# Performance work log

Measured on AMD Instinct MI355X. Metric: run time of the kernel, lower is better.

The kernel has to match this reference:

```python
"""Hybrid decoder trunk: DEPTH layers, each with three parallel causal token mixers and a dense SwiGLU channel mixer.

Per layer:
  h = RMSNorm(x); one combined input projection h @ w_in gives the columns of all mixers plus three branch gates.
  A: multi-scale causal mean pooling (windows 2/4/8/16 over four channel groups) minus the token, per-group linear map, per-channel scale.
  B: stick-breaking attention (no softmax, no positions, strictly causal), swept in 128-query blocks.
  C: HGRN2 gated linear recurrence with state expansion (chunkwise scan), per-layer forget lower bound, head RMSNorm and swish output gate.
  Each branch is projected to D_MODEL, merged by per-channel sigmoid gates, then one output projection and a residual add.
  Then RMSNorm + SwiGLU FFN + residual, then a per-layer input embedding p[i] projected to D_MODEL, gated by sigmoid(RMSNorm(x) @ W) and added.
Final RMSNorm.

Inputs:  x (BATCH, SEQ, D_MODEL) float32, p (DEPTH, BATCH, SEQ, 256) float32, stacked per-layer weights.
Output:  (BATCH, SEQ, D_MODEL).
"""
import jax, jax.numpy as jnp
from jax import lax
import numpy as np

D_MODEL = 2048
BATCH = 4
SEQ = 2048
DEPTH = 2

POOL_WIDTH = D_MODEL // 4
POOL_WINDOWS = (2, 4, 8, 16)
POOL_GROUPS = len(POOL_WINDOWS)
POOL_GROUP_DIM = POOL_WIDTH // POOL_GROUPS
SB_HEAD_DIM = 128
SB_WIDTH = D_MODEL // 2
SB_HEADS = SB_WIDTH // SB_HEAD_DIM
Q_BLOCK = 128
HG_HEAD_DIM = 128
HG_WIDTH = D_MODEL // 4
HG_HEADS = HG_WIDTH // HG_HEAD_DIM
HG_CHUNK = 64
LB_FLOOR = 1e-20
N_BRANCH = 3
D_FF = -(-8 * D_MODEL // (3 * 256)) * 256
PLE_DIM = 256
EPS = 1e-6

IN_SPLITS = (POOL_WIDTH, SB_WIDTH, SB_WIDTH, SB_WIDTH,
             HG_WIDTH, HG_WIDTH, HG_WIDTH, HG_WIDTH, N_BRANCH * D_MODEL)
IN_COLS = sum(IN_SPLITS)


def rms_norm(x, g):
    xf = x.astype(jnp.float32)
    y = xf * lax.rsqrt(jnp.mean(xf * xf, axis=-1, keepdims=True) + EPS)
    return (y * g.astype(jnp.float32)).astype(x.dtype)


def pool_mixer(u, w_group, scale):
    """u (B,S,POOL_WIDTH) -> (B,S,POOL_WIDTH). Trailing-window means via cumulative sums."""
    B, S, _ = u.shape
    ug = u.reshape(B, S, POOL_GROUPS, POOL_GROUP_DIM).astype(jnp.float32)
    c = jnp.cumsum(ug, axis=1)
    pos = jnp.arange(S)
    means = []
    for gi, w in enumerate(POOL_WINDOWS):
        cp = jnp.pad(c[:, :, gi], ((0, 0), (w, 0), (0, 0)))
        win_sum = cp[:, w:w + S] - cp[:, :S]
        cnt = jnp.minimum(pos + 1, w).astype(jnp.float32)
        means.append(win_sum / cnt[None, :, None])
    mean = jnp.stack(means, axis=2)
    mixed = (mean - ug).astype(u.dtype)
    y = jnp.einsum('bsgc,gcd->bsgd', mixed, w_group)
    return y.reshape(B, S, POOL_WIDTH) * scale


def stick_breaking_attention(q, k, v):
    """q,k,v (B,H,S,Dh). A[t,s] = beta_ts * prod_{s<j<t}(1-beta_tj), s<t, beta = sigmoid(q.k/sqrt(d))."""
    S = q.shape[2]
    scale = SB_HEAD_DIM ** -0.5
    outs = []
    for blk in range(S // Q_BLOCK):
        q0 = blk * Q_BLOCK
        kend = q0 + Q_BLOCK
        qb = q[:, :, q0:kend]
        kb = k[:, :, :kend]
        vb = v[:, :, :kend]
        z = jnp.einsum('bhtd,bhsd->bhts', qb, kb).astype(jnp.float32) * scale
        tpos = q0 + jnp.arange(Q_BLOCK)
        spos = jnp.arange(kend)
        mask = spos[None, :] < tpos[:, None]
        log_1mb = jnp.where(mask, jax.nn.log_sigmoid(-z), 0.0)
        later = lax.cumsum(log_1mb, axis=3, reverse=True) - log_1mb
        a = jnp.where(mask, jnp.exp(jax.nn.log_sigmoid(z) + later), 0.0)
        outs.append(jnp.einsum('bhts,bhsd->bhtd', a.astype(v.dtype), vb))
    return jnp.concatenate(outs, axis=2)


def hgrn2_recurrence(q, k, v, log_f):
    """S_t = diag(f_t) S_{t-1} + k_t v_t^T (k = 1-f), o_t = S_t^T q_t. Inputs (B,H,S,D) float32."""
    B, H, S, Dk = q.shape
    Dv = v.shape[-1]
    n = S // HG_CHUNK

    def to_chunks(a):
        return a.reshape(B, H, n, HG_CHUNK, a.shape[-1]).transpose(2, 0, 1, 3, 4)

    qc, kc, vc, fc = to_chunks(q), to_chunks(k), to_chunks(v), to_chunks(log_f)
    causal = jnp.tril(jnp.ones((HG_CHUNK, HG_CHUNK), dtype=bool))[:, :, None]

    def step(state, inp):
        qi, ki, vi, fi = inp
        b = jnp.cumsum(fi, axis=2)
        o_inter = jnp.einsum('bhtk,bhkv->bhtv', qi * jnp.exp(b), state)
        diff = b[:, :, :, None, :] - b[:, :, None, :, :]
        decay = jnp.where(causal, jnp.exp(jnp.minimum(diff, 0.0)), 0.0)
        scores = jnp.einsum('bhtk,bhsk,bhtsk->bhts', qi, ki, decay)
        o_intra = jnp.einsum('bhts,bhsv->bhtv', scores, vi)
        b_last = b[:, :, -1:, :]
        k_dec = ki * jnp.exp(b_last - b)
        new_state = state * jnp.exp(b_last[:, :, 0, :, None]) + jnp.einsum('bhsk,bhsv->bhkv', k_dec, vi)
        return new_state, o_inter + o_intra

    state0 = jnp.zeros((B, H, Dk, Dv), jnp.float32)
    _, ys = lax.scan(step, state0, (qc, kc, vc, fc))
    return ys.transpose(1, 2, 0, 3, 4).reshape(B, H, S, Dv)


def setup_inputs(seed: int = 0) -> dict:
    key = jax.random.key(seed)
    ks = jax.random.split(key, 20)
    f32 = jnp.float32

    def dense(k, shape, fan_in):
        return jax.random.normal(k, shape, f32) * (fan_in ** -0.5)

    def gain(k, shape):
        return 1.0 + 0.02 * jax.random.normal(k, shape, f32)

    return {
        "x": jax.random.normal(ks[0], (BATCH, SEQ, D_MODEL), f32),
        "p": jax.random.normal(ks[1], (DEPTH, BATCH, SEQ, PLE_DIM), f32),
        "norm_mix": gain(ks[2], (DEPTH, D_MODEL)),
        "w_in": dense(ks[3], (DEPTH, D_MODEL, IN_COLS), D_MODEL),
        "pool_w": dense(ks[4], (DEPTH, POOL_GROUPS, POOL_GROUP_DIM, POOL_GROUP_DIM), POOL_GROUP_DIM),
        "pool_scale": gain(ks[5], (DEPTH, POOL_WIDTH)),
        "hg_lb": 0.1 * jax.random.normal(ks[6], (DEPTH, HG_WIDTH), f32),
        "hg_norm": gain(ks[7], (DEPTH, HG_WIDTH)),
        "w_br_pool": dense(ks[8], (DEPTH, POOL_WIDTH, D_MODEL), POOL_WIDTH),
        "w_br_sb": dense(ks[9], (DEPTH, SB_WIDTH, D_MODEL), SB_WIDTH),
        "w_br_hg": dense(ks[10], (DEPTH, HG_WIDTH, D_MODEL), HG_WIDTH),
        "w_out": dense(ks[11], (DEPTH, D_MODEL, D_MODEL), D_MODEL),
        "norm_ffn": gain(ks[12], (DEPTH, D_MODEL)),
        "w_gate_up": dense(ks[13], (DEPTH, D_MODEL, 2 * D_FF), D_MODEL),
        "w_down": dense(ks[14], (DEPTH, D_FF, D_MODEL), D_FF),
        "norm_ple": gain(ks[15], (DEPTH, D_MODEL)),
        "w_ple_gate": dense(ks[16], (DEPTH, D_MODEL, D_MODEL), D_MODEL),
        "w_ple_proj": dense(ks[17], (DEPTH, PLE_DIM, D_MODEL), PLE_DIM),
        "norm_final": gain(ks[18], (D_MODEL,)),
    }


def reference(x, p, norm_mix, w_in, pool_w, pool_scale, hg_lb, hg_norm, w_br_pool, w_br_sb, w_br_hg,
              w_out, norm_ffn, w_gate_up, w_down, norm_ple, w_ple_gate, w_ple_proj, norm_final):
    B, S, _ = x.shape
    split_points = [int(c) for c in np.cumsum(IN_SPLITS)[:-1]]

    def heads(t, n):
        return t.reshape(B, S, n, -1).transpose(0, 2, 1, 3)

    def merge(t):
        return t.transpose(0, 2, 1, 3).reshape(B, S, -1)

    lb_sm = jax.nn.softmax(hg_lb.astype(jnp.float32), axis=0)
    lower_bounds = jnp.cumsum(lb_sm, axis=0) - lb_sm[0:1]

    for i in range(DEPTH):
        h = rms_norm(x, norm_mix[i])
        proj = h @ w_in[i]
        u_pool, sq, sk, sv, zf, hv, hq, og, gl = jnp.split(proj, split_points, axis=-1)

        y_pool = pool_mixer(u_pool, pool_w[i], pool_scale[i])

        y_sb = merge(stick_breaking_attention(heads(sq, SB_HEADS), heads(sk, SB_HEADS), heads(sv, SB_HEADS)))

        lb = jnp.clip(lower_bounds[i], 0.0, 1.0)
        zf32 = zf.astype(jnp.float32)
        log_f = jnp.logaddexp(jnp.log(jnp.maximum(lb, LB_FLOOR)),
                              jnp.log1p(-jnp.minimum(lb, 1.0 - 1e-6)) + jax.nn.log_sigmoid(zf32))
        k_in = (1.0 - lb) * jax.nn.sigmoid(-zf32)
        q_hg = jax.nn.silu(hq.astype(jnp.float32))
        o = hgrn2_recurrence(heads(q_hg, HG_HEADS), heads(k_in, HG_HEADS),
                             heads(hv.astype(jnp.float32), HG_HEADS), heads(log_f, HG_HEADS))
        o = o * lax.rsqrt(jnp.mean(o * o, axis=-1, keepdims=True) + EPS)
        y_hg = (merge(o) * hg_norm[i].astype(jnp.float32) * jax.nn.silu(og.astype(jnp.float32))).astype(x.dtype)

        gates = jax.nn.sigmoid(gl).reshape(B, S, N_BRANCH, D_MODEL)
        mixed = (gates[:, :, 0] * (y_pool @ w_br_pool[i])
                 + gates[:, :, 1] * (y_sb @ w_br_sb[i])
                 + gates[:, :, 2] * (y_hg @ w_br_hg[i]))
        x = x + mixed @ w_out[i]

        h = rms_norm(x, norm_ffn[i])
        g_ff, u_ff = jnp.split(h @ w_gate_up[i], 2, axis=-1)
        x = x + (jax.nn.silu(g_ff) * u_ff) @ w_down[i]

        ple_gate = jax.nn.sigmoid(rms_norm(x, norm_ple[i]) @ w_ple_gate[i])
        x = x + ple_gate * (p[i] @ w_ple_proj[i])

    return rms_norm(x, norm_final)
```

## Files before the change

### kernel.hip

```cpp
#include <hip/hip_runtime.h>
#include <hip/hip_cooperative_groups.h>
#include <cstdio>
#include <cstdint>
namespace cg = cooperative_groups;

#ifndef PHMASK
#define PHMASK 0xFFFF
#endif
#ifndef REP_MASK
#define REP_MASK 0
#endif
#ifndef EXTRA_SYNCS
#define EXTRA_SYNCS 0
#endif
#ifndef CHAIN_TWICE
#define CHAIN_TWICE 0
#endif
#ifndef MK_MULTI
#define MK_MULTI 0
#endif

typedef unsigned short bf16_t;
typedef short bf16x8 __attribute__((ext_vector_type(8)));
typedef short s16x4 __attribute__((ext_vector_type(4)));
// ... 83 lines not shown
                for (int n = 0; n < 2; ++n) acc[a][b][m][n] = (f32x4){0.f, 0.f, 0.f, 0.f};
    bf16x8 At[4][2], B0[2][2], B1[2][2];
    const char* cA = (const char*)g.A + (size_t)cur.pm * tstepA + (size_t)PG8_KOFS(cur) * 2; const char* cB = (const char*)g.Bt + (size_t)cur.pn * tstepB + (size_t)PG8_KOFS(cur) * 2;
    PG8_STAGE(PG8_SB(0, 0), cB, offB); PG8_STAGE(PG8_SB(0, 1), cB + hstepB, offB); PG8_STAGE(PG8_SA(0, 0), cA, offA); PG8_STAGE(PG8_SA(0, 1), cA + hstepA, offA);
    if (wr == 1) PG8_BAR;
    PG8_WAIT_V(2); PG8_BAR;
    PG8_STAGE(PG8_SB(1, 0), cB + kstep, offB); PG8_STAGE(PG8_SA(1, 0), cA + kstep, offA); PG8_STAGE(PG8_SB(1, 1), cB + hstepB + kstep, offB);
    PG8_WAIT_V(6); PG8_BAR;
    for (;;) {
        const bool has_next = S.next(ui + 1, nxt);
        const char* nA = has_next ? (const char*)g.A + (size_t)nxt.pm * tstepA + (size_t)PG8_KOFS(nxt) * 2 : cA;
        const char* nB = has_next ? (const char*)g.Bt + (size_t)nxt.pn * tstepB + (size_t)PG8_KOFS(nxt) * 2 : cB;
        const int nt = PG8_NT(cur);
        for (int t = 0; t < nt; t += 2) {
            const bool last = (t == nt - 2);
            const char* a1 = cA + (size_t)(t + 1) * kstep;
            const char* a2 = last ? nA : cA + (size_t)(t + 2) * kstep; const char* b2 = last ? nB : cB + (size_t)(t + 2) * kstep;
            const char* a3 = a2 + kstep; const char* b3 = b2 + kstep;
            PG8_LDB(B0, 0, 0); PG8_LDB(B1, 0, 1); PG8_SCHED; PG8_LDA(At, 0, 0); PG8_STAGE(PG8_SA(1, 1), a1 + hstepA, offA);
            PG8_WAIT_V(8); PG8_WAIT_L(0); PG8_BAR; PG8_MMA(0, 0, At, B0); PG8_MMA(0, 1, At, B1); PG8_BAR; PG8_SCHED;
            PG8_LDA(At, 0, 1); PG8_STAGE(PG8_SB(0, 0), b2, offB); PG8_STAGE(PG8_SB(0, 1), b2 + hstepB, offB); PG8_STAGE(PG8_SA(0, 0), a2, offA);
            PG8_WAIT_V(8); PG8_WAIT_L(0); PG8_BAR; PG8_MMA(1, 0, At, B0); PG8_MMA(1, 1, At, B1); PG8_BAR; PG8_SCHED;
            PG8_LDB(B0, 1, 0); PG8_LDB(B1, 1, 1); PG8_SCHED; PG8_LDA(At, 1, 0); PG8_STAGE(PG8_SA(0, 1), a2 + hstepA, offA);
            PG8_WAIT_V(8); PG8_WAIT_L(0); PG8_BAR; PG8_MMA(0, 0, At, B0); PG8_MMA(0, 1, At, B1); PG8_BAR; PG8_SCHED;
            PG8_LDA(At, 1, 1); PG8_STAGE(PG8_SB(1, 0), b3, offB); PG8_STAGE(PG8_SB(1, 1), b3 + hstepB, offB); PG8_STAGE(PG8_SA(1, 0), a3, offA);
            PG8_WAIT_V(8); PG8_WAIT_L(0); PG8_BAR; PG8_MMA(1, 0, At, B0); PG8_MMA(1, 1, At, B1); PG8_BAR; PG8_SCHED;
        }
        if (wr == 0) PG8_BAR;
        const bool keep = E(acc, cur, wr, wc, fr, fq);
        if (!has_next) break;
        if (!keep) {
#pragma unroll
        for (int a = 0; a < 2; ++a)
#pragma unroll
            for (int b = 0; b < 2; ++b)
#pragma unroll
                for (int m = 0; m < 4; ++m)
#pragma unroll
                    for (int n = 0; n < 2; ++n) acc[a][b][m][n] = (f32x4){0.f, 0.f, 0.f, 0.f};
        }
        cur = nxt; cA = nA; cB = nB; ++ui;
        if (wr == 1) PG8_BAR;
    }
    PG8_WAIT_V(0);
    PG8_BAR;
#undef PG8_SA
#undef PG8_SB
#undef PG8_STAGE
#undef PG8_LDA
#undef PG8_LDB
#undef PG8_MMA
#undef PG8_WAIT_V
#undef PG8_WAIT_L
#undef PG8_BAR
#undef PG8_SCHED
#undef PG8_KOFS
#undef PG8_NT
}
}

constexpr size_t MiB = 1u << 20;
constexpr size_t WS_CTL = 0;
constexpr size_t WS_W0 = 1 * MiB;
constexpr size_t WL_IN = 0, WL_BR = 46 * MiB, WL_OUT = 54 * MiB, WL_GU = 62 * MiB, WL_DN = 106 * MiB, WL_PG = 128 * MiB, WL_PP = 136 * MiB, WL_SIZE = 137 * MiB;
constexpr size_t WS_H = WS_W0 + 2 * WL_SIZE;
constexpr size_t WS_X = WS_H + 32 * MiB;
constexpr size_t WS_U = WS_X + 64 * MiB;
constexpr size_t WS_SQ = WS_U + 16 * MiB;
constexpr size_t WS_SK = WS_SQ + 16 * MiB;
constexpr size_t WS_VT = WS_SK + 16 * MiB;
constexpr size_t WS_ZF = WS_VT + 16 * MiB;
constexpr size_t WS_HV = WS_ZF + 16 * MiB;
constexpr size_t WS_HQ = WS_HV + 8 * MiB;
constexpr size_t WS_OG = WS_HQ + 16 * MiB;
constexpr size_t WS_GT = WS_OG + 8 * MiB;
constexpr size_t WS_ACT = WS_GT;
constexpr size_t WS_Y = WS_GT + 96 * MiB;
constexpr size_t WS_MIX = WS_Y + 32 * MiB;
constexpr size_t WS_PB = WS_MIX + 32 * MiB;
constexpr size_t WS_HVT = WS_PB + 8 * MiB;
constexpr size_t WS_HDEC = WS_HVT + 8 * MiB;
constexpr size_t WS_HB = WS_HDEC + 1 * MiB;
constexpr size_t WS_PPB = WS_HB + 32 * MiB;
constexpr size_t WS_END = WS_PPB + 32 * MiB;
constexpr size_t WS_HOI = WS_MIX;
constexpr size_t WS_HQD = WS_MIX + 16 * MiB;
constexpr size_t WS_HKD = WS_MIX + 24 * MiB;
constexpr size_t CTL_SS = 65536;
constexpr size_t CTL_ZERO = CTL_SS + 7 * TT * 4;

constexpr int LDS_PSUM_OFF = 132096;
typedef f32x4 AccT[2][2][4][2];
#define EPI_LOOP_BEGIN  const int row0_ = u.pm * 256 + wr * 64 + fr; \
    _Pragma("unroll") for (int ai = 0; ai < 2; ++ai) _Pragma("unroll") for (int m = 0; m < 4; ++m) { const int row = row0_ + ai * 128 + m * 16; \
    _Pragma("unroll") for (int bj = 0; bj < 2; ++bj) { const int col = u.pn * 256 + bj * 128 + wc * 32 + 8 * fq; f32x4 v0 = acc[ai][bj][m][0], v1 = acc[ai][bj][m][1];
#define EPI_LOOP_END }}
__device__ __forceinline__ float rstd_of(float ss) { return __builtin_amdgcn_rsqf(ss * (1.0f / DM) + EPS); }
__device__ __forceinline__ float rstd_row(const float* SSP, int row) { const f32x4 a = *(const f32x4*)(SSP + (size_t)row * 8), b = *(const f32x4*)(SSP + (size_t)row * 8 + 4);
    return rstd_of(((a[0] + a[1]) + (a[2] + a[3])) + ((b[0] + b[1]) + (b[2] + b[3]))); }
__device__ __forceinline__ void ps_write(int rit, int wc, float sq) {
    extern __shared__ __attribute__((aligned(16))) unsigned char lds_e_[];
    ((float*)(lds_e_ + LDS_PSUM_OFF))[rit * 4 + wc] = sq;
}
__device__ __forceinline__ void ps_finish(float* SSP, const pg8::Unit& u, int wr, int wc, int fr, int fq) {
    extern __shared__ __attribute__((aligned(16))) unsigned char lds_e_[];
    const float* PS = (const float*)(lds_e_ + LDS_PSUM_OFF);
    asm volatile("s_waitcnt lgkmcnt(0)" ::: "memory"); __builtin_amdgcn_s_barrier(); asm volatile("" ::: "memory");
    const int t_ = (wr * 4 + wc) * 64 + fq * 16 + fr;
    if (t_ < 256) { const f32x4 p = *(const f32x4*)(PS + t_ * 4); SSP[(size_t)(u.pm * 256 + t_) * 8 + u.pn] = (p[0] + p[1]) + (p[2] + p[3]); }
}
__device__ __forceinline__ void load_rstd4(const float* SSP, int row0, float (&rs)[4]) {
    f32x4 pa[4], pb[4];
#pragma unroll
    for (int m = 0; m < 4; ++m) { const float* p = SSP + (size_t)(row0 + m * 16) * 8; pa[m] = *(const f32x4*)p; pb[m] = *(const f32x4*)(p + 4); }
#pragma unroll
    for (int m = 0; m < 4; ++m) rs[m] = rstd_of(((pa[m][0] + pa[m][1]) + (pa[m][2] + pa[m][3])) + ((pb[m][0] + pb[m][1]) + (pb[m][2] + pb[m][3])));
    __builtin_amdgcn_sched_barrier(0);
}
#define EPI_LOOP_END_R }}}
#define EPI_LOOP_BEGIN_R(SSP)  const int row0_ = u.pm * 256 + wr * 64 + fr; \
    _Pragma("unroll") for (int ai = 0; ai < 2; ++ai) { float rs4_[4]; load_rstd4((SSP), row0_ + ai * 128, rs4_); \
    _Pragma("unroll") for (int m = 0; m < 4; ++m) { const int row = row0_ + ai * 128 + m * 16; const float rs_ = rs4_[m]; \
    _Pragma("unroll") for (int bj = 0; bj < 2; ++bj) { const int col = u.pn * 256 + bj * 128 + wc * 32 + 8 * fq; f32x4 v0 = acc[ai][bj][m][0] * rs_, v1 = acc[ai][bj][m][1] * rs_;

__device__ __forceinline__ u32x4 pack8v(f32x4 v0, f32x4 v1) { u32x4 w; w.x = cvt_pk_bf16(v0[0], v0[1]); w.y = cvt_pk_bf16(v0[2], v0[3]); w.z = cvt_pk_bf16(v1[0], v1[1]); w.w = cvt_pk_bf16(v1[2], v1[3]); return w; }

struct EpiIn {
    unsigned char* ws; int ssofs;
    __device__ __forceinline__ bool operator()(AccT& acc, const pg8::Unit& u, int wr, int wc, int fr, int fq) const {
        float* U = (float*)(ws + WS_U); bf16_t* SQ = (bf16_t*)(ws + WS_SQ); bf16_t* SK = (bf16_t*)(ws + WS_SK); bf16_t* VT = (bf16_t*)(ws + WS_VT); float* ZF = (float*)(ws + WS_ZF);
        bf16_t* HV = (bf16_t*)(ws + WS_HV); float* HQ = (float*)(ws + WS_HQ); bf16_t* OG = (bf16_t*)(ws + WS_OG); bf16_t* GT = (bf16_t*)(ws + WS_GT);
        const float* SS = (const float*)(ws + WS_X) + (size_t)ssofs * 8; const float qscale = 0.08838834764831845f * 1.4426950408889634f;
        const int colt = u.pn * 256;
        if (colt < 512) {
            EPI_LOOP_BEGIN_R(SS) float* p = U + (size_t)row * 512 + col; *(f32x4*)p = v0; *(f32x4*)(p + 4) = v1; EPI_LOOP_END_R
        } else if (colt < 1536) {
            const float s = qscale;
            EPI_LOOP_BEGIN_R(SS) *(u32x4*)(SQ + (size_t)row * 1024 + (col - 512)) = pack8v(v0 * s, v1 * s); EPI_LOOP_END_R
        } else if (colt < 2560) {
            EPI_LOOP_BEGIN_R(SS) *(u32x4*)(SK + (size_t)row * 1024 + (col - 1536)) = pack8v(v0, v1); EPI_LOOP_END_R
        } else if (colt < 3584) {
            EPI_LOOP_BEGIN_R(SS) const int cc = col - 2560, hh = cc >> 7, d = cc & 127, b = row >> 11, s = row & 2047;
                bf16_t* p = VT + (((size_t)(b * 8 + hh) * 128 + d) << 11) + s; const u32x4 w = pack8v(v0, v1);
                p[0] = (bf16_t)(w.x & 0xffff); p[2048] = (bf16_t)(w.x >> 16); p[2 * 2048] = (bf16_t)(w.y & 0xffff); p[3 * 2048] = (bf16_t)(w.y >> 16);
                p[4 * 2048] = (bf16_t)(w.z & 0xffff); p[5 * 2048] = (bf16_t)(w.z >> 16); p[6 * 2048] = (bf16_t)(w.w & 0xffff); p[7 * 2048] = (bf16_t)(w.w >> 16); EPI_LOOP_END_R
        } else if (colt < 4096) {
            EPI_LOOP_BEGIN_R(SS) float* p = ZF + (size_t)row * 512 + (col - 3584); *(f32x4*)p = v0; *(f32x4*)(p + 4) = v1; EPI_LOOP_END_R
        } else if (colt < 4608) {
            EPI_LOOP_BEGIN_R(SS) *(u32x4*)(HV + (size_t)row * 512 + (col - 4096)) = pack8v(v0, v1); EPI_LOOP_END_R
        } else if (colt < 5120) {
            EPI_LOOP_BEGIN_R(SS)
#pragma unroll
                for (int j = 0; j < 4; ++j) { v0[j] = v0[j] * sigmoidf_(v0[j]); v1[j] = v1[j] * sigmoidf_(v1[j]); }
                float* p = HQ + (size_t)row * 512 + (col - 4608); *(f32x4*)p = v0; *(f32x4*)(p + 4) = v1; EPI_LOOP_END_R
        } else if (colt < 5632) {
            EPI_LOOP_BEGIN_R(SS)
#pragma unroll
                for (int j = 0; j < 4; ++j) { v0[j] = v0[j] * sigmoidf_(v0[j]); v1[j] = v1[j] * sigmoidf_(v1[j]); }
                *(u32x4*)(OG + (size_t)row * 512 + (col - 5120)) = pack8v(v0, v1); EPI_LOOP_END_R
        } else {
            EPI_LOOP_BEGIN_R(SS)
#pragma unroll
                for (int j = 0; j < 4; ++j) { v0[j] = sigmoidf_(v0[j]); v1[j] = sigmoidf_(v1[j]); }
                *(u32x4*)(GT + (size_t)row * 6144 + (col - 5632)) = pack8v(v0, v1); EPI_LOOP_END_R
        }
        return false;
    }
// ... 151 lines not shown
    }
}

__device__ __forceinline__ void final_norm_rows(const bf16_t* XB, const float* SS, const float* G, float* OF) {
    const int tid_ = opaque_tid(); const int lane = tid_ & 63, gw = blockIdx.x * 8 + (tid_ >> 6), ngw = gridDim.x * 8;
    for (int row = gw; row < TT; row += ngw) {
        const float rstd = rstd_row(SS, row);
#pragma unroll
        for (int j = 0; j < 4; ++j) { const u32x4 w = ((const u32x4*)(XB + (size_t)row * DM))[lane + 64 * j];
            const f32x4 ga = ((const f32x4*)G)[2 * (lane + 64 * j)], gb = ((const f32x4*)G)[2 * (lane + 64 * j) + 1];
            f32x4 y0, y1; y0[0] = bflo(w.x) * rstd * ga[0]; y0[1] = bfhi(w.x) * rstd * ga[1]; y0[2] = bflo(w.y) * rstd * ga[2]; y0[3] = bfhi(w.y) * rstd * ga[3];
            y1[0] = bflo(w.z) * rstd * gb[0]; y1[1] = bfhi(w.z) * rstd * gb[1]; y1[2] = bflo(w.w) * rstd * gb[2]; y1[3] = bfhi(w.w) * rstd * gb[3];
            ((f32x4*)(OF + (size_t)row * DM))[2 * (lane + 64 * j)] = y0; ((f32x4*)(OF + (size_t)row * DM))[2 * (lane + 64 * j) + 1] = y1; }
    }
}
__device__ __forceinline__ void rows_bf16_ss(const float* X, bf16_t* OB, float* SSO) {
    const int tid_ = opaque_tid(); const int lane = tid_ & 63, gw = blockIdx.x * 8 + (tid_ >> 6), ngw = gridDim.x * 8;
    for (int row = gw; row < TT; row += ngw) {
        const f32x4* xr = (const f32x4*)(X + (size_t)row * DM) + lane; float s = 0.f;
#pragma unroll
        for (int j = 0; j < 8; ++j) { const f32x4 v = xr[64 * j]; s += (v[0] * v[0] + v[1] * v[1]) + (v[2] * v[2] + v[3] * v[3]);
            u32x2 w; w.x = cvt_pk_bf16(v[0], v[1]); w.y = cvt_pk_bf16(v[2], v[3]); ((u32x2*)(OB + (size_t)row * DM))[lane + 64 * j] = w; }
        s = wave_sum(s, lane); if (lane == 0) { float z = 0.f; asm volatile("" : "+v"(z)); *(f32x4*)(SSO + (size_t)row * 8) = (f32x4){s, z, z, z}; *(f32x4*)(SSO + (size_t)row * 8 + 4) = (f32x4){z, z, z, z}; }
    }
}
struct TJob { const float* src; const float* gain; bf16_t* dst; int N, ldd, k0, n0, drow0, dk0; };
__device__ __forceinline__ TJob tjob_decode(const Args& a, int it) {
    constexpr int C_IN = 16 * 92, C_BP = 4 * 16, C_BS = 8 * 16, C_BH = 4 * 16, C_OUT = 256, C_GU = 16 * 88, C_DN = 44 * 16, C_PG = 256, C_PP = 2 * 16;
    constexpr int PER_L = C_IN + C_BP + C_BS + C_BH + C_OUT + C_GU + C_DN + C_PG + C_PP;
    const int L = it / PER_L; int r = it - L * PER_L;
    unsigned char* wl = a.ws + WS_W0 + (size_t)L * WL_SIZE;
    TJob J; J.gain = nullptr; J.dk0 = 0; int nkb, gu = 0;
    if (r < C_IN) { J.src = a.in[3] + (size_t)L * DM * INC; J.N = INC; J.dst = (bf16_t*)(wl + WL_IN); J.ldd = DM; nkb = 16; J.gain = a.in[2] + (size_t)L * DM; }
    else if ((r -= C_IN) < C_BP) { J.src = a.in[8] + (size_t)L * 512 * DM; J.N = DM; J.dst = (bf16_t*)(wl + WL_BR); J.ldd = DM; nkb = 4; }
    else if ((r -= C_BP) < C_BS) { J.src = a.in[9] + (size_t)L * 1024 * DM; J.N = DM; J.dst = (bf16_t*)(wl + WL_BR); J.ldd = DM; J.dk0 = 512; nkb = 8; }
    else if ((r -= C_BS) < C_BH) { J.src = a.in[10] + (size_t)L * 512 * DM; J.N = DM; J.dst = (bf16_t*)(wl + WL_BR); J.ldd = DM; J.dk0 = 1536; nkb = 4; }
    else if ((r -= C_BH) < C_OUT) { J.src = a.in[11] + (size_t)L * DM * DM; J.N = DM; J.dst = (bf16_t*)(wl + WL_OUT); J.ldd = DM; nkb = 16; }
    else if ((r -= C_OUT) < C_GU) { J.src = a.in[13] + (size_t)L * DM * 2 * DFF; J.N = 2 * DFF; J.dst = (bf16_t*)(wl + WL_GU); J.ldd = DM; nkb = 16; gu = 1; J.gain = a.in[12] + (size_t)L * DM; }
    else if ((r -= C_GU) < C_DN) { J.src = a.in[14] + (size_t)L * DFF * DM; J.N = DM; J.dst = (bf16_t*)(wl + WL_DN); J.ldd = DFF; nkb = 44; }
    else if ((r -= C_DN) < C_PG) { J.src = a.in[16] + (size_t)L * DM * DM; J.N = DM; J.dst = (bf16_t*)(wl + WL_PG); J.ldd = DM; nkb = 16; J.gain = a.in[15] + (size_t)L * DM; }
    else { r -= C_PG; J.src = a.in[17] + (size_t)L * PLE * DM; J.N = DM; J.dst = (bf16_t*)(wl + WL_PP); J.ldd = PLE; nkb = 2; }
    const int nb = r / nkb, kb = r - nb * nkb;
    J.drow0 = nb * 128; if (gu) J.drow0 = nb < 44 ? 256 * nb : 256 * (nb - 44) + 128;
    J.k0 = kb * 128; J.n0 = nb * 128;
    return J;
}
__device__ __forceinline__ void tjob_load(const TJob& J, int tid, f32x4 (&v)[8]) {
#pragma unroll
    for (int p = 0; p < 8; ++p) { const int k = p * 16 + (tid >> 5), c = (tid & 31) * 4;
        v[p] = __builtin_nontemporal_load((const f32x4*)(J.src + (size_t)(J.k0 + k) * J.N + J.n0 + c)); if (J.gain) v[p] = v[p] * J.gain[J.k0 + k]; }
}
__device__ __forceinline__ void tjob_finish(const TJob& J, int tid, const f32x4 (&v)[8], float* sm) {
#pragma unroll
    for (int p = 0; p < 8; ++p) { const int k = p * 16 + (tid >> 5), c = (tid & 31) * 4; float* s = sm + k * 129 + c; s[0] = v[p][0]; s[1] = v[p][1]; s[2] = v[p][2]; s[3] = v[p][3]; }
    __syncthreads();
#pragma unroll
    for (int i = 0; i < 4; ++i) { const int item = tid + 512 * i, c = item & 15, n = item >> 4; const float* s = sm + (8 * c) * 129 + n;
        u32x4 w; w.x = cvt_pk_bf16(s[0], s[129]); w.y = cvt_pk_bf16(s[2 * 129], s[3 * 129]); w.z = cvt_pk_bf16(s[4 * 129], s[5 * 129]); w.w = cvt_pk_bf16(s[6 * 129], s[7 * 129]);
        *(u32x4*)(J.dst + (size_t)(J.drow0 + n) * J.ldd + J.dk0 + J.k0 + 8 * c) = w; }
    __syncthreads();
}

__device__ __forceinline__ void prologue_phase(const Args& a, unsigned char* lds) {
    float* sm = (float*)lds;
    constexpr int N_ITEMS = NLAYER * (16 * 92 + 4 * 16 + 8 * 16 + 4 * 16 + 256 + 16 * 88 + 44 * 16 + 256 + 2 * 16);
    {   const int tid = opaque_tid();
        int it = blockIdx.x;
        if (it < N_ITEMS) {
            TJob J = tjob_decode(a, it); f32x4 v[8]; tjob_load(J, tid, v);
            for (;;) {
                const int itn = it + gridDim.x; const bool more = itn < N_ITEMS;
                TJob Jn = J; f32x4 vn[8];
#pragma unroll
                for (int p = 0; p < 8; ++p) vn[p] = v[p];
                if (more) { Jn = tjob_decode(a, itn); tjob_load(Jn, tid, vn); }
                tjob_finish(J, tid, v, sm);
                if (!more) break;
                J = Jn; it = itn;
#pragma unroll
                for (int p = 0; p < 8; ++p) v[p] = vn[p];
            }
        }
    }
    { const f32x4* ps = (const f32x4*)a.in[1]; u32x2* pd = (u32x2*)(a.ws + WS_PB); const int n4 = NLAYER * TT * PLE / 4;
      for (int i = blockIdx.x * 512 + opaque_tid(); i < n4; i += gridDim.x * 512) { const f32x4 v = ps[i]; u32x2 w; w.x = cvt_pk_bf16(v[0], v[1]); w.y = cvt_pk_bf16(v[2], v[3]); pd[i] = w; } }
    rows_bf16_ss(a.in[0], (bf16_t*)(a.ws + WS_H), (float*)(a.ws + WS_X));
}

__device__ __forceinline__ void pool_unit(unsigned char* lds, int tile, int gi, int L, const Args& a) {
    float* Wl = (float*)lds; float* uw = Wl + 128 * 128; float* mx = uw + 47 * 128;
    const int tid = opaque_tid();
    const float* U = (const float*)(a.ws + WS_U);
    const float* PW = a.in[4] + ((size_t)L * 4 + gi) * 128 * 128;
    const int t0 = tile * 32, s0 = t0 & (SEQ - 1);
#pragma unroll
    for (int i = 0; i < 8; ++i) ((f32x4*)Wl)[tid + 512 * i] = ((const f32x4*)PW)[tid + 512 * i];
    for (int i = tid; i < 47 * 32; i += 512) { const int rr = i >> 5, c4 = i & 31; const int sp = s0 - 15 + rr;
        f32x4 v = (f32x4){0.f, 0.f, 0.f, 0.f};
        if (sp >= 0) v = *(const f32x4*)(U + (size_t)(t0 - 15 + rr) * 512 + gi * 128 + c4 * 4);
        ((f32x4*)uw)[i] = v; }
    __syncthreads();
    const int w = 2 << gi;
    for (int i = tid; i < 32 * 128; i += 512) { const int tt = i >> 7, c = i & 127; float s = 0.f;
        for (int j = 0; j < w; ++j) s += uw[(15 + tt - j) * 128 + c];
        const int cnt = min(s0 + tt + 1, w);
        mx[i] = s / (float)cnt - uw[(15 + tt) * 128 + c]; }
    __syncthreads();
    const int d = tid & 127, tg = tid >> 7;
    float acc[8];
#pragma unroll
    for (int j = 0; j < 8; ++j) acc[j] = 0.f;
    for (int c = 0; c < 128; c += 4) {
        const float w0 = Wl[c * 128 + d], w1 = Wl[(c + 1) * 128 + d], w2 = Wl[(c + 2) * 128 + d], w3 = Wl[(c + 3) * 128 + d];
#pragma unroll
        for (int j = 0; j < 8; ++j) { const f32x4 mv = *(const f32x4*)(mx + (tg * 8 + j) * 128 + c); acc[j] += mv[0] * w0 + mv[1] * w1 + mv[2] * w2 + mv[3] * w3; }
    }
    const float sc = a.in[5][(size_t)L * 512 + gi * 128 + d];
    bf16_t* Y = (bf16_t*)(a.ws + WS_Y);
#pragma unroll
    for (int j = 0; j < 8; ++j) Y[(size_t)(t0 + tg * 8 + j) * 2048 + gi * 128 + d] = (bf16_t)(cvt_pk_bf16(acc[j] * sc, 0.f) & 0xffff);
    __syncthreads();
}

__device__ __forceinline__ void attn_unit(unsigned char* lds, int b, int h, int qb, const Args& a) {
    const bf16_t* SQ = (const bf16_t*)(a.ws + WS_SQ); const bf16_t* SK = (const bf16_t*)(a.ws + WS_SK); const bf16_t* VT = (const bf16_t*)(a.ws + WS_VT);
    bf16_t* Y = (bf16_t*)(a.ws + WS_Y);
    const int tid = opaque_tid(), lane = tid & 63, wid = tid >> 6, r = lane & 31, hi = lane >> 5;
    const int q0 = qb * 256, qw0 = q0 + wid * 32;
    const size_t rowbase = (size_t)b * SEQ;
    constexpr int KBY = 64 * 272, VBY = 128 * 144, BUF = KBY + VBY;
    volatile unsigned* FLG = (volatile unsigned*)(lds + 2 * BUF);
    bf16x8 qf[8];
    { const bf16_t* qp = SQ + (rowbase + qw0 + r) * 1024 + h * 128 + hi * 8;
#pragma unroll
      for (int ds = 0; ds < 8; ++ds) qf[ds] = *(const bf16x8*)(qp + ds * 16); }
    f32x16 o[4];
#pragma unroll
    for (int i = 0; i < 4; ++i)
#pragma unroll
        for (int j = 0; j < 16; ++j) o[i][j] = 0.f;
    float R = 1.f;
    const int jmax = qb * 4 + 3;
    u32x4 st[4];
#define ATT_LOAD(jj) do { _Pragma("unroll") for (int i = 0; i < 2; ++i) { const int ch = tid + 512 * i; \
        st[i] = *(const u32x4*)(SK + (rowbase + 64 * (jj) + (ch >> 4)) * 1024 + h * 128 + (ch & 15) * 8); \
        st[2 + i] = *(const u32x4*)(VT + (((size_t)(b * 8 + h) * 128 + (ch >> 3)) << 11) + 64 * (jj) + (ch & 7) * 8); } } while (0)
#define ATT_STORE(bufp) do { _Pragma("unroll") for (int i = 0; i < 2; ++i) { const int ch = tid + 512 * i; \
        *(u32x4*)((bufp) + (ch >> 4) * 272 + (ch & 15) * 16) = st[i]; *(u32x4*)((bufp) + KBY + (ch >> 3) * 144 + (ch & 7) * 16) = st[2 + i]; } } while (0)
    ATT_LOAD(jmax); ATT_STORE(lds);
    __syncthreads();
    for (int j = jmax; j >= 0; --j) {
        const int cur = (jmax - j) & 1;
        if (j > 0) ATT_LOAD(j - 1);
        if (64 * j <= qw0 + 31) {
            const unsigned char* Kb = lds + cur * BUF; const unsigned char* Vb = Kb + KBY;
            f32x16 p[2];
#pragma unroll
            for (int hh = 0; hh < 2; ++hh) {
#pragma unroll
                for (int jj = 0; jj < 16; ++jj) p[hh][jj] = 0.f;
#pragma unroll
                for (int ds = 0; ds < 8; ++ds) { const bf16x8 ka = *(const bf16x8*)(Kb + (32 * hh + r) * 272 + (16 * ds + 8 * hi) * 2); p[hh] = MFMA32(ka, qf[ds], p[hh]); }
            }
            const int t = qw0 + r; const int sbase = 64 * j + 4 * hi;
            float G[8];
#define ATT_ELEM(MASKED) \
            _Pragma("unroll") for (int hh = 0; hh < 2; ++hh) \
                _Pragma("unroll") for (int g = 0; g < 4; ++g) { \
                    float mm[4], bb[4]; \
                    _Pragma("unroll") for (int i = 0; i < 4; ++i) { const float uu = __builtin_amdgcn_exp2f(p[hh][4 * g + i]); \
                        const float mi = __builtin_amdgcn_rcpf(1.0f + uu); \
                        if (MASKED) { const int s = sbase + 32 * hh + 8 * g + i; const bool valid = s < t; mm[i] = valid ? mi : 1.0f; bb[i] = valid ? 1.0f - mi : 0.0f; } \
                        else { mm[i] = mi; bb[i] = 1.0f - mi; } } \
                    const float e2 = mm[3], e1 = mm[2] * e2, e0 = mm[1] * e1; \
                    G[hh * 4 + g] = mm[0] * e0; \
                    p[hh][4 * g + 0] = bb[0] * e0; p[hh][4 * g + 1] = bb[1] * e1; p[hh][4 * g + 2] = bb[2] * e2; p[hh][4 * g + 3] = bb[3]; \
                }
            if (64 * j + 63 < qw0) { ATT_ELEM(false) } else { ATT_ELEM(true) }
#undef ATT_ELEM
            float X = 1.0f;
#pragma unroll
            for (int idx = 7; idx >= 0; --idx) { const float gp = shflx(G[idx], 32, lane); const float f = X * (hi == 0 ? gp : 1.0f) * R;
                const int hh = idx >> 2, g = idx & 3;
#pragma unroll
                for (int i = 0; i < 4; ++i) p[hh][4 * g + i] *= f;
                X *= G[idx] * gp; }
            R *= X;
            bf16x8 pa[4];
#pragma unroll
            for (int kb = 0; kb < 4; ++kb) { const int hh = kb >> 1, b8 = (kb & 1) * 8;
                pa[kb] = pack8(p[hh][b8], p[hh][b8 + 1], p[hh][b8 + 2], p[hh][b8 + 3], p[hh][b8 + 4], p[hh][b8 + 5], p[hh][b8 + 6], p[hh][b8 + 7]); }
#pragma unroll
            for (int kb = 0; kb < 4; ++kb)
#pragma unroll
                for (int db = 0; db < 4; ++db) { const unsigned char* vp = Vb + (32 * db + r) * 144 + (16 * kb + 4 * hi) * 2;
                    const s16x4 lo = *(const s16x4*)vp, hi4 = *(const s16x4*)(vp + 16);
                    const bf16x8 vf = (bf16x8){lo[0], lo[1], lo[2], lo[3], hi4[0], hi4[1], hi4[2], hi4[3]};
                    o[db] = MFMA32(pa[kb], vf, o[db]); }
        }
        { const bool wdone = __builtin_amdgcn_ballot_w64(R != 0.0f) == 0ull;
          if (lane == 0) FLG[cur * 8 + wid] = wdone ? 1u : 0u; }
        if (j > 0) ATT_STORE(lds + (cur ^ 1) * BUF);
        __syncthreads();
// ... 350 lines not shown
```

Before: 2.597 ms.

## Run pool mixer group projection on bf16 MFMA with pre-transposed weights

The pool unit's per-group 128x128 linear map moves from scalar fp32 FMAs over an LDS-staged weight tile to 32x32 bf16 MFMA instructions. Weights are converted once at setup into a transposed bf16 buffer in workspace and loaded straight into registers. The pooled activations are stored as bf16 in padded LDS rows. This drops the 64KB fp32 weight staging and the scalar inner loop. The cost is bf16 rounding of both operands, and only 4 of the 8 waves do the matmul.

```diff
diff --git a/kernel.hip b/kernel.hip
--- a/kernel.hip
+++ b/kernel.hip
@@ -189,7 +189,8 @@
 constexpr size_t WS_HDEC = WS_HVT + 8 * MiB;
 constexpr size_t WS_HB = WS_HDEC + 1 * MiB;
 constexpr size_t WS_PPB = WS_HB + 32 * MiB;
-constexpr size_t WS_END = WS_PPB + 32 * MiB;
+constexpr size_t WS_PWT = WS_PPB + 32 * MiB;
+constexpr size_t WS_END = WS_PWT + 1 * MiB;
 constexpr size_t WS_HOI = WS_MIX;
 constexpr size_t WS_HQD = WS_MIX + 16 * MiB;
 constexpr size_t WS_HKD = WS_MIX + 24 * MiB;
@@ -507,43 +508,45 @@
             }
         }
     }
+    { for (int i = blockIdx.x * 512 + opaque_tid(); i < NLAYER * 4 * 128 * 128; i += gridDim.x * 512) { const int c = i & 127, d = (i >> 7) & 127, lg = i >> 14;
+        ((bf16_t*)(a.ws + WS_PWT))[i] = (bf16_t)(cvt_pk_bf16(a.in[4][((size_t)lg * 128 + c) * 128 + d], 0.f) & 0xffff); } }
     { const f32x4* ps = (const f32x4*)a.in[1]; u32x2* pd = (u32x2*)(a.ws + WS_PB); const int n4 = NLAYER * TT * PLE / 4;
       for (int i = blockIdx.x * 512 + opaque_tid(); i < n4; i += gridDim.x * 512) { const f32x4 v = ps[i]; u32x2 w; w.x = cvt_pk_bf16(v[0], v[1]); w.y = cvt_pk_bf16(v[2], v[3]); pd[i] = w; } }
     rows_bf16_ss(a.in[0], (bf16_t*)(a.ws + WS_H), (float*)(a.ws + WS_X));
 }
 
 __device__ __forceinline__ void pool_unit(unsigned char* lds, int tile, int gi, int L, const Args& a) {
-    float* Wl = (float*)lds; float* uw = Wl + 128 * 128; float* mx = uw + 47 * 128;
-    const int tid = opaque_tid();
+    float* uw = (float*)lds; unsigned char* MX = lds + 47 * 128 * 4;
+    const int tid = opaque_tid(), lane = tid & 63, wid = tid >> 6, r = lane & 31, hi = lane >> 5;
     const float* U = (const float*)(a.ws + WS_U);
-    const float* PW = a.in[4] + ((size_t)L * 4 + gi) * 128 * 128;
     const int t0 = tile * 32, s0 = t0 & (SEQ - 1);
-#pragma unroll
-    for (int i = 0; i < 8; ++i) ((f32x4*)Wl)[tid + 512 * i] = ((const f32x4*)PW)[tid + 512 * i];
     for (int i = tid; i < 47 * 32; i += 512) { const int rr = i >> 5, c4 = i & 31; const int sp = s0 - 15 + rr;
         f32x4 v = (f32x4){0.f, 0.f, 0.f, 0.f};
         if (sp >= 0) v = *(const f32x4*)(U + (size_t)(t0 - 15 + rr) * 512 + gi * 128 + c4 * 4);
         ((f32x4*)uw)[i] = v; }
+    bf16x8 bw[8];
+    if (wid < 4) { const bf16_t* wp = (const bf16_t*)(a.ws + WS_PWT) + ((size_t)(L * 4 + gi) * 128 + 32 * wid + r) * 128 + 8 * hi;
+#pragma unroll
+        for (int ks = 0; ks < 8; ++ks) bw[ks] = *(const bf16x8*)(wp + 16 * ks); }
     __syncthreads();
     const int w = 2 << gi;
     for (int i = tid; i < 32 * 128; i += 512) { const int tt = i >> 7, c = i & 127; float s = 0.f;
         for (int j = 0; j < w; ++j) s += uw[(15 + tt - j) * 128 + c];
         const int cnt = min(s0 + tt + 1, w);
-        mx[i] = s / (float)cnt - uw[(15 + tt) * 128 + c]; }
-    __syncthreads();
-    const int d = tid & 127, tg = tid >> 7;
-    float acc[8];
-#pragma unroll
-    for (int j = 0; j < 8; ++j) acc[j] = 0.f;
-    for (int c = 0; c < 128; c += 4) {
-        const float w0 = Wl[c * 128 + d], w1 = Wl[(c + 1) * 128 + d], w2 = Wl[(c + 2) * 128 + d], w3 = Wl[(c + 3) * 128 + d];
-#pragma unroll
-        for (int j = 0; j < 8; ++j) { const f32x4 mv = *(const f32x4*)(mx + (tg * 8 + j) * 128 + c); acc[j] += mv[0] * w0 + mv[1] * w1 + mv[2] * w2 + mv[3] * w3; }
-    }
-    const float sc = a.in[5][(size_t)L * 512 + gi * 128 + d];
-    bf16_t* Y = (bf16_t*)(a.ws + WS_Y);
-#pragma unroll
-    for (int j = 0; j < 8; ++j) Y[(size_t)(t0 + tg * 8 + j) * 2048 + gi * 128 + d] = (bf16_t)(cvt_pk_bf16(acc[j] * sc, 0.f) & 0xffff);
+        *(bf16_t*)(MX + tt * 272 + c * 2) = (bf16_t)(cvt_pk_bf16(s / (float)cnt - uw[(15 + tt) * 128 + c], 0.f) & 0xffff); }
+    __syncthreads();
+    if (wid < 4) {
+        f32x16 o;
+#pragma unroll
+        for (int j = 0; j < 16; ++j) o[j] = 0.f;
+#pragma unroll
+        for (int ks = 0; ks < 8; ++ks) { const bf16x8 am = *(const bf16x8*)(MX + r * 272 + (16 * ks + 8 * hi) * 2); o = MFMA32(am, bw[ks], o); }
+        const int d = gi * 128 + 32 * wid + r;
+        const float sc = a.in[5][(size_t)L * 512 + d];
+        bf16_t* Y = (bf16_t*)(a.ws + WS_Y);
+#pragma unroll
+        for (int reg = 0; reg < 16; ++reg) Y[(size_t)(t0 + crow(reg, hi)) * 2048 + d] = (bf16_t)(cvt_pk_bf16(o[reg] * sc, 0.f) & 0xffff);
+    }
     __syncthreads();
 }
 
```

New measurement: 2.457 ms. 5.4% less time.
